# Performance work log

Hardware: AMD Instinct MI355X
Metric: run time of the kernel (lower is better)

The kernel has to match this reference:

```python
import math
import jax, jax.numpy as jnp
from jax import lax

D_MODEL = 1024
BATCH = 32
SEQ = 2048
DEPTH = 2
DEC_BATCH = 16
DEC_SEQ = 32
PAST_LEN = 4096

Q_BLOCK = 128
HEAD_DIM = 64
SB_WIDTH = D_MODEL // 2
SB_HEADS = SB_WIDTH // HEAD_DIM
SSM_WIDTH = D_MODEL // 4
SSM_GROUP = 16
SSM_GROUPS = SSM_WIDTH // SSM_GROUP
SSM_STATE = 64
RWKV_WIDTH = D_MODEL // 4
RWKV_HEADS = RWKV_WIDTH // HEAD_DIM
RWKV_LORA = 32
RWKV_SHIFT = 3 * RWKV_WIDTH + 2 * RWKV_LORA
MIX_WIDTH = SB_WIDTH + SSM_WIDTH + RWKV_WIDTH
IN_SPLITS = (SB_WIDTH, 2 * SB_WIDTH, 3 * SB_WIDTH, 4 * SB_WIDTH,
             4 * SB_WIDTH + SSM_WIDTH, 4 * SB_WIDTH + 2 * SSM_WIDTH,
             4 * SB_WIDTH + 2 * SSM_WIDTH + RWKV_SHIFT)
D_IN = IN_SPLITS[-1] + RWKV_WIDTH
RMS_EPS = 1e-6
GN_EPS = 64e-5
DECAY_SCALE = math.exp(-0.5)


def rms_norm(x, w):
    xf = x.astype(jnp.float32)
    return xf * lax.rsqrt(jnp.mean(xf * xf, axis=-1, keepdims=True) + RMS_EPS) * w.astype(jnp.float32)


def sb_block(qb, k, v, q_start):
    tq, tk = qb.shape[1], k.shape[1]
    z = jnp.einsum('bqhd,bkhd->bhqk', qb, k).astype(jnp.float32) * (HEAD_DIM ** -0.5)
    qpos = q_start + jnp.arange(tq)
    kpos = jnp.arange(tk)
    mask = kpos[None, :] < qpos[:, None]
    log_keep = jnp.where(mask, jax.nn.log_sigmoid(-z), 0.0)
    later = lax.cumsum(log_keep, axis=3, reverse=True) - log_keep
    a = jnp.where(mask, jnp.exp(jax.nn.log_sigmoid(z) + later), 0.0)
    return jnp.einsum('bhqk,bkhd->bqhd', a.astype(v.dtype), v)


def stick_breaking(q, k_all, v_all, q_start):
    lq = q.shape[1]
    outs = []
    for s in range(0, lq, Q_BLOCK):
        e = min(s + Q_BLOCK, lq)
        kend = q_start + e
        outs.append(sb_block(q[:, s:e], k_all[:, :kend], v_all[:, :kend], q_start + s))
    return jnp.concatenate(outs, axis=1)


def _complex_affine_combine(e1, e2):
    a1r, a1i, b1r, b1i = e1
    a2r, a2i, b2r, b2i = e2
    return (a1r * a2r - a1i * a2i, a1r * a2i + a1i * a2r,
            a2r * b1r - a2i * b1i + b2r, a2r * b1i + a2i * b1r + b2i)


def s5_branch(u, h0_re, h0_im, lam_re, lam_im, log_dt, b_re, b_im, c_re, c_im, d, w_glu, b_glu):
    f32 = jnp.float32
    bsz, l, _ = u.shape
    dt = jnp.exp(log_dt.astype(f32))[:, None]
    lr = jnp.minimum(lam_re.astype(f32), -1e-4)
    li = lam_im.astype(f32)
    er = jnp.exp(lr * dt)
    ar, ai = er * jnp.cos(li * dt), er * jnp.sin(li * dt)
    den = lr * lr + li * li
    fr = ((ar - 1.0) * lr + ai * li) / den
    fi = (ai * lr - (ar - 1.0) * li) / den
    br, bi = b_re.astype(f32), b_im.astype(f32)
    bbr = fr[..., None] * br - fi[..., None] * bi
    bbi = fr[..., None] * bi + fi[..., None] * br
    ug = u.astype(f32).reshape(bsz, l, SSM_GROUPS, SSM_GROUP)
    bu_r = jnp.einsum('blgc,gpc->blgp', ug, bbr)
    bu_i = jnp.einsum('blgc,gpc->blgp', ug, bbi)
    a_r = jnp.broadcast_to(ar, bu_r.shape)
    a_i = jnp.broadcast_to(ai, bu_r.shape)
    _, _, hr, hi = lax.associative_scan(_complex_affine_combine, (a_r, a_i, bu_r, bu_i), axis=1)
    if h0_re is not None:
        t = jnp.arange(1, l + 1, dtype=f32)[:, None, None]
        et = jnp.exp(lr * dt * t)
        p_r, p_i = et * jnp.cos(li * dt * t), et * jnp.sin(li * dt * t)
        h0r = h0_re.astype(f32)[:, None]
        h0i = h0_im.astype(f32)[:, None]
        hr = hr + p_r * h0r - p_i * h0i
        hi = hi + p_r * h0i + p_i * h0r
    y = (jnp.einsum('blgp,gcp->blgc', hr, c_re.astype(f32))
         - jnp.einsum('blgp,gcp->blgc', hi, c_im.astype(f32))
         + d.astype(f32) * ug)
    y = jax.nn.gelu(y.reshape(bsz, l, SSM_WIDTH))
    z = y @ w_glu.astype(f32) + b_glu.astype(f32)
    val, gate = jnp.split(z, 2, axis=-1)
    return val * jax.nn.sigmoid(gate), hr[:, -1], hi[:, -1]


def wkv7_scan(s0, r, decay, kt, v, kh, bh):
    def step(s, inp):
        r_t, w_t, k_t, v_t, kh_t, b_t = inp
        sa = jnp.einsum('bhvk,bhk->bhv', s, kh_t)
        s = s * w_t[:, :, None, :] - sa[..., None] * b_t[:, :, None, :] + v_t[..., None] * k_t[:, :, None, :]
        return s, jnp.einsum('bhvk,bhk->bhv', s, r_t)
    xs = tuple(jnp.moveaxis(t, 1, 0) for t in (r, decay, kt, v, kh, bh))
    s_final, ys = lax.scan(step, s0, xs)
    return jnp.moveaxis(ys, 0, 1), s_final


def rwkv7_branch(c_proj, prev_row, s0, mu, w0, w2, a0, a2, k_k, k_a, u_bonus, ln_w, ln_b):
    f32 = jnp.float32
    bsz, l, _ = c_proj.shape
    cp = c_proj.astype(f32)
    prev = jnp.zeros((bsz, 1, RWKV_SHIFT), f32) if prev_row is None else prev_row.astype(f32)[:, None]
    shifted = jnp.concatenate([prev, cp[:, :-1]], axis=1)
    xc = cp + mu.astype(f32) * (shifted - cp)
    r, k, v, w_lo, a_lo = jnp.split(
        xc, (RWKV_WIDTH, 2 * RWKV_WIDTH, 3 * RWKV_WIDTH, 3 * RWKV_WIDTH + RWKV_LORA), axis=-1)
    decay = jnp.exp(-DECAY_SCALE * jax.nn.sigmoid(w0.astype(f32) + jnp.tanh(w_lo) @ w2.astype(f32)))
    a = jax.nn.sigmoid(a0.astype(f32) + a_lo @ a2.astype(f32))
    hs = lambda t: t.reshape(bsz, l, RWKV_HEADS, HEAD_DIM)
    kk = hs(k * k_k.astype(f32))
    kh = kk * lax.rsqrt(jnp.sum(kk * kk, axis=-1, keepdims=True) + 1e-12)
    kt = hs(k * (1.0 + (a - 1.0) * k_a.astype(f32)))
    r, v, decay, a = hs(r), hs(v), hs(decay), hs(a)
    if s0 is None:
        s0 = jnp.zeros((bsz, RWKV_HEADS, HEAD_DIM, HEAD_DIM), f32)
    ys, s_final = wkv7_scan(s0.astype(f32), r, decay, kt, v, kh, a * kh)
    mean = jnp.mean(ys, axis=-1, keepdims=True)
    var = jnp.mean((ys - mean) ** 2, axis=-1, keepdims=True)
    y = ((ys - mean) * lax.rsqrt(var + GN_EPS)).reshape(bsz, l, RWKV_WIDTH) * ln_w.astype(f32) + ln_b.astype(f32)
    bonus = jnp.sum(r * kt * u_bonus.astype(f32), axis=-1, keepdims=True) * v
    y = y + bonus.reshape(bsz, l, RWKV_WIDTH)
    return y, s_final, cp[:, -1]


def mixer_layer(x, p, past):
    f32 = jnp.float32
    bsz, l, _ = x.shape
    h = rms_norm(x, p['norm_w']).astype(x.dtype)
    proj = h @ p['w_in']
    q, k, v, g_a, u, g_b, c_proj, g_c = jnp.split(proj, IN_SPLITS, axis=-1)
    heads = lambda t: t.reshape(bsz, l, SB_HEADS, HEAD_DIM)
    q = rms_norm(heads(q), p['q_norm_w']).astype(x.dtype)
    k = rms_norm(heads(k), p['k_norm_w']).astype(x.dtype)
    v = heads(v)
    if past is None:
        k_all, v_all, q_start = k, v, 0
        h0_re, h0_im, s0, prev_row = None, None, None, None
    else:
        k_all = jnp.concatenate([past['k'].astype(k.dtype), k], axis=1)
        v_all = jnp.concatenate([past['v'].astype(v.dtype), v], axis=1)
        q_start = past['k'].shape[1]
        h0_re, h0_im, s0, prev_row = past['ssm_re'], past['ssm_im'], past['wkv'], past['shift']
    y_a = stick_breaking(q, k_all, v_all, q_start).reshape(bsz, l, SB_WIDTH).astype(f32)
    y_a = y_a * jax.nn.silu(g_a.astype(f32))
    y_b, ssm_re, ssm_im = s5_branch(u, h0_re, h0_im, p['ssm_lambda_re'], p['ssm_lambda_im'], p['ssm_log_dt'],
                                    p['ssm_b_re'], p['ssm_b_im'], p['ssm_c_re'], p['ssm_c_im'], p['ssm_d'],
                                    p['ssm_w_glu'], p['ssm_b_glu'])
    y_b = y_b * jax.nn.silu(g_b.astype(f32))
    y_c, wkv, shift = rwkv7_branch(c_proj, prev_row, s0, p['rwkv_mu'], p['rwkv_w0'], p['rwkv_w2'],
                                   p['rwkv_a0'], p['rwkv_a2'], p['rwkv_k_k'], p['rwkv_k_a'], p['rwkv_u'],
                                   p['rwkv_ln_w'], p['rwkv_ln_b'])
    y_c = y_c * jax.nn.silu(g_c.astype(f32))
    mix = jnp.concatenate([y_a, y_b, y_c], axis=-1).astype(x.dtype)
    x_new = x + mix @ p['w_out']
    return x_new, (k, v, ssm_re, ssm_im, wkv, shift)


def setup_inputs(seed: int = 0) -> dict:
    key = jax.random.key(seed)
    keys = list(jax.random.split(key, 40))
    f32 = jnp.float32

    def nrm(shape, scale):
        return scale * jax.random.normal(keys.pop(), shape, f32)

    def unif(shape, lo, hi):
        return jax.random.uniform(keys.pop(), shape, f32, lo, hi)

    lam_im0 = math.pi * jnp.arange(SSM_STATE, dtype=f32)
    return {
        'x_prompt': nrm((BATCH, SEQ, D_MODEL), 1.0),
        'x_sample': nrm((DEC_BATCH, DEC_SEQ, D_MODEL), 1.0),
        'cache_k': nrm((DEPTH, DEC_BATCH, PAST_LEN, SB_HEADS, HEAD_DIM), 1.0),
        'cache_v': nrm((DEPTH, DEC_BATCH, PAST_LEN, SB_HEADS, HEAD_DIM), 1.0),
        'state_ssm_re': nrm((DEPTH, DEC_BATCH, SSM_GROUPS, SSM_STATE), 0.3),
        'state_ssm_im': nrm((DEPTH, DEC_BATCH, SSM_GROUPS, SSM_STATE), 0.3),
        'state_wkv': nrm((DEPTH, DEC_BATCH, RWKV_HEADS, HEAD_DIM, HEAD_DIM), 0.3),
        'state_shift': nrm((DEPTH, DEC_BATCH, RWKV_SHIFT), 1.0),
        'norm_w': 1.0 + nrm((DEPTH, D_MODEL), 0.01),
        'w_in': nrm((DEPTH, D_MODEL, D_IN), D_MODEL ** -0.5),
        'q_norm_w': 1.0 + nrm((DEPTH, HEAD_DIM), 0.01),
        'k_norm_w': 1.0 + nrm((DEPTH, HEAD_DIM), 0.01),
        'ssm_lambda_re': -0.5 + nrm((DEPTH, SSM_GROUPS, SSM_STATE), 0.01),
        'ssm_lambda_im': lam_im0 + nrm((DEPTH, SSM_GROUPS, SSM_STATE), 0.01),
        'ssm_log_dt': unif((DEPTH, SSM_GROUPS), math.log(1e-3), math.log(1e-1)),
        'ssm_b_re': nrm((DEPTH, SSM_GROUPS, SSM_STATE, SSM_GROUP), (2 * SSM_GROUP) ** -0.5),
        'ssm_b_im': nrm((DEPTH, SSM_GROUPS, SSM_STATE, SSM_GROUP), (2 * SSM_GROUP) ** -0.5),
        'ssm_c_re': nrm((DEPTH, SSM_GROUPS, SSM_GROUP, SSM_STATE), SSM_STATE ** -0.5),
        'ssm_c_im': nrm((DEPTH, SSM_GROUPS, SSM_GROUP, SSM_STATE), SSM_STATE ** -0.5),
        'ssm_d': nrm((DEPTH, SSM_GROUPS, SSM_GROUP), 1.0),
        'ssm_w_glu': nrm((DEPTH, SSM_WIDTH, 2 * SSM_WIDTH), SSM_WIDTH ** -0.5),
        'ssm_b_glu': nrm((DEPTH, 2 * SSM_WIDTH), 0.01),
        'rwkv_mu': unif((DEPTH, RWKV_SHIFT), 0.0, 1.0),
        'rwkv_w0': nrm((DEPTH, RWKV_WIDTH), 0.5),
        'rwkv_w2': nrm((DEPTH, RWKV_LORA, RWKV_WIDTH), RWKV_LORA ** -0.5),
        'rwkv_a0': nrm((DEPTH, RWKV_WIDTH), 0.1),
        'rwkv_a2': nrm((DEPTH, RWKV_LORA, RWKV_WIDTH), RWKV_LORA ** -0.5),
        'rwkv_k_k': 0.85 + nrm((DEPTH, RWKV_WIDTH), 0.01),
# ... rest of the reference not shown
```

## Files before the change

### kernel.hip

```cpp
#include <hip/hip_runtime.h>
#include <hip/hip_cooperative_groups.h>
#include <cstdio>
namespace cg = cooperative_groups;

#define PROBE_GEMM0 0
#define PROBE_MIX 0
#ifndef MULTI_LAUNCH
#define MULTI_LAUNCH 0
#endif

#define DI __device__ __forceinline__
typedef unsigned short bf16_t;
typedef short bf16x8 __attribute__((ext_vector_type(8)));
typedef float f32x16 __attribute__((ext_vector_type(16)));
typedef unsigned u32x4 __attribute__((ext_vector_type(4)));
typedef unsigned u32x2 __attribute__((ext_vector_type(2)));
#define MFMA(a, b, c) __builtin_amdgcn_mfma_f32_32x32x16_bf16((a), (b), (c), 0, 0, 0)

constexpr int NT = 512;
constexpr int NTOK_P = 65536, NTOK = 66048, D_IN = 3648;
constexpr int OFF_Q = 0, OFF_K = 512, OFF_V = 1024, OFF_GA = 1536, OFF_U = 2048, OFF_GB = 2304, OFF_C = 2560, OFF_GC = 3392;
constexpr size_t O_Y = 0, O_KP = 67633152, O_VP = 134742016, O_SREP = 201850880, O_SIMP = 201916416, O_WKVP = 201981952,
                 O_SHP = 203030528, O_KS = 203083776, O_VS = 203608064, O_SRES = 204132352, O_SIMS = 204165120,
                 O_WKVS = 204197888, O_SHS = 204722176, O_END = 204748800;
// ... 413 lines not shown
      const float sp = fmaxf(z[i], 0.f) + __logf(1.f + e);
      lk[i] = msk ? -sp : 0.f;
    }
    float suf = 0.f;
#pragma unroll
    for (int i = 15; i >= 0; --i) { lat[i] = suf; suf += lk[i]; }
    const float other = __shfl_xor(suf, 32);
    const float base = run + (h == 0 ? other : 0.f);
    float a[16];
#pragma unroll
    for (int i = 0; i < 16; ++i) {
      const bool msk = (!diag) || (16 * h + i < r);
      a[i] = msk ? __expf(z[i] + lk[i] + base + lat[i]) : 0.f;
    }
    run += suf + other;
    __builtin_amdgcn_wave_barrier();
#pragma unroll
    for (int s2 = 0; s2 < 2; ++s2) {
      u32x4 t; t.x = pk2(a[8 * s2], a[8 * s2 + 1]); t.y = pk2(a[8 * s2 + 2], a[8 * s2 + 3]); t.z = pk2(a[8 * s2 + 4], a[8 * s2 + 5]); t.w = pk2(a[8 * s2 + 6], a[8 * s2 + 7]);
      const bf16x8 pf = __builtin_bit_cast(bf16x8, t);
#pragma unroll
      for (int dt = 0; dt < 2; ++dt) {
        const bf16_t* vp = vl + (16 * h + 8 * s2) * VS + 32 * dt + r;
        bf16x8 vf;
#pragma unroll
        for (int j = 0; j < 8; ++j) vf[j] = (short)vp[j * VS];
        o[dt] = MFMA(vf, pf, o[dt]);
      }
    }
    __builtin_amdgcn_wave_barrier();
    if (__all(run < -104.f)) break;
  }
  const int tok = tq0 + r;
#pragma unroll
  for (int dt = 0; dt < 2; ++dt)
#pragma unroll
    for (int g = 0; g < 4; ++g) {
      const int d0 = 32 * dt + 8 * g + 4 * h;
      u32x2 ga = *(const u32x2*)(p.P + (size_t)tok * D_IN + OFF_GA + hd * 64 + d0);
      u32x2 ov;
      ov.x = pk2(o[dt][4 * g] * siluf_(bflo(ga.x)), o[dt][4 * g + 1] * siluf_(bfhi(ga.x)));
      ov.y = pk2(o[dt][4 * g + 2] * siluf_(bflo(ga.y)), o[dt][4 * g + 3] * siluf_(bfhi(ga.y)));
      *(u32x2*)(p.mix + (size_t)tok * 1024 + hd * 64 + d0) = ov;
    }
}

constexpr int S5_BU = 8192;
constexpr int S5_LDS = S5_BU + 8704 + 1024;
DI void s5_disc(const Params& p, int lg, int pi, float dt, float& ar, float& ai, float& fr, float& fi) {
  const float lr = fminf(p.lam_re[lg * 64 + pi], -1e-4f), li = p.lam_im[lg * 64 + pi];
  const float er = expf(lr * dt);
  ar = er * cosf(li * dt); ai = er * sinf(li * dt);
  const float den = lr * lr + li * li;
  fr = ((ar - 1.f) * lr + ai * li) / den; fi = (ai * lr - (ar - 1.f) * li) / den;
}
DI void s5_item(const Params& p, int layer, int item, char* lds) {
  float* BU = (float*)lds;
  char* Himg = lds + S5_BU;
  bf16_t* Ub = (bf16_t*)(lds + S5_BU + 8704);
  const int lane = TID & 63, r = lane & 31, h = lane >> 5;
  const int seq = item >> 4, g = item & 15;
  const bool sample = seq >= 32;
  const int b = sample ? seq - 32 : seq, L = sample ? 32 : 2048, tok0 = sample ? NTOK_P + b * 32 : b * 2048;
  const int lg = layer * 16 + g;
  const float dt = expf(p.log_dt[lg]);
  float ar, ai, fr_, fi_;
  s5_disc(p, lg, lane, dt, ar, ai, fr_, fi_);
  bf16x8 bbf[4];
#pragma unroll
  for (int half = 0; half < 2; ++half) {
    const int pi = 32 * half + r;
    float a_r, a_i, f_r, f_i;
    s5_disc(p, lg, pi, dt, a_r, a_i, f_r, f_i);
    const float* brp = p.b_re + ((size_t)lg * 64 + pi) * 16 + 8 * h;
    const float* bip = p.b_im + ((size_t)lg * 64 + pi) * 16 + 8 * h;
    float re[8], im[8];
#pragma unroll
    for (int j = 0; j < 8; ++j) { const float br = brp[j], bi = bip[j]; re[j] = f_r * br - f_i * bi; im[j] = f_r * bi + f_i * br; }
    u32x4 t0, t1;
    t0.x = pk2(re[0], re[1]); t0.y = pk2(re[2], re[3]); t0.z = pk2(re[4], re[5]); t0.w = pk2(re[6], re[7]);
    t1.x = pk2(im[0], im[1]); t1.y = pk2(im[2], im[3]); t1.z = pk2(im[4], im[5]); t1.w = pk2(im[6], im[7]);
    bbf[half] = __builtin_bit_cast(bf16x8, t0);
    bbf[2 + half] = __builtin_bit_cast(bf16x8, t1);
  }
  bf16x8 cf[8];
#pragma unroll
  for (int s = 0; s < 8; ++s) {
    u32x4 t; t.x = 0; t.y = 0; t.z = 0; t.w = 0;
    if (r < 16) {
      const int k0 = 16 * s + 8 * h;
      const float* src = (s < 4 ? p.c_re : p.c_im) + ((size_t)lg * 16 + r) * 64 + (k0 & 63);
      const float sg = s < 4 ? 1.f : -1.f;
      const float4 c0 = *(const float4*)src, c1 = *(const float4*)(src + 4);
      t.x = pk2(sg * c0.x, sg * c0.y); t.y = pk2(sg * c0.z, sg * c0.w); t.z = pk2(sg * c1.x, sg * c1.y); t.w = pk2(sg * c1.z, sg * c1.w);
    }
    cf[s] = __builtin_bit_cast(bf16x8, t);
  }
  const float dl = p.ssm_d[lg * 16 + (r & 15)];
  float hr = 0.f, hi = 0.f;
  if (sample) { hr = p.st_re[((size_t)(layer * 16 + b) * 16 + g) * 64 + lane]; hi = p.st_im[((size_t)(layer * 16 + b) * 16 + g) * 64 + lane]; }
  f32x16 zero;
#pragma unroll
  for (int i = 0; i < 16; ++i) zero[i] = 0.f;
  const bf16_t* upb = p.P + (size_t)(tok0 + r) * D_IN + OFF_U + g * 16 + 8 * h;
  bf16x8 uf = *(const bf16x8*)upb;
  for (int t0 = 0; t0 < L; t0 += 32) {
    const bf16x8 ucur = uf;
    if (t0 + 32 < L) uf = *(const bf16x8*)(upb + (size_t)(t0 + 32) * D_IN);
    *(bf16x8*)(Ub + r * 16 + 8 * h) = ucur;
    f32x16 d[4];
#pragma unroll
    for (int tile = 0; tile < 4; ++tile) d[tile] = MFMA(ucur, bbf[tile], zero);
#pragma unroll
    for (int hf = 0; hf < 2; ++hf) {
#pragma unroll
      for (int tile = 0; tile < 4; ++tile)
#pragma unroll
        for (int i = 0; i < 8; ++i) BU[((i & 3) + 8 * (i >> 2) + 4 * h) * 128 + 32 * tile + r] = d[tile][8 * hf + i];
      __builtin_amdgcn_wave_barrier();
#pragma unroll
      for (int tt = 0; tt < 16; ++tt) {
        const int t = 16 * hf + tt;
        const float bur = BU[tt * 128 + lane], bui = BU[tt * 128 + 64 + lane];
        const float nhr = ar * hr - ai * hi + bur, nhi = ar * hi + ai * hr + bui;
        hr = nhr; hi = nhi;
        *(bf16_t*)(Himg + t * 272 + lane * 2) = (bf16_t)f2bf(hr);
        *(bf16_t*)(Himg + t * 272 + 128 + lane * 2) = (bf16_t)f2bf(hi);
      }
      __builtin_amdgcn_wave_barrier();
    }
    f32x16 yacc = zero;
#pragma unroll
    for (int s = 0; s < 8; ++s) {
      const bf16x8 af = *(const bf16x8*)(Himg + r * 272 + s * 32 + h * 16);
      yacc = MFMA(af, cf[s], yacc);
    }
    if (r < 16) {
#pragma unroll
      for (int i = 0; i < 16; ++i) {
        const int t = (i & 3) + 8 * (i >> 2) + 4 * h;
        const float yv = yacc[i] + dl * bf2f(Ub[t * 16 + r]);
        const float gl = yv / (1.f + __expf(-1.5957691216f * (yv + 0.044715f * yv * yv * yv)));
        p.yb[(size_t)(tok0 + t0 + t) * 256 + g * 16 + r] = (bf16_t)f2bf(gl);
      }
    }
    __builtin_amdgcn_wave_barrier();
  }
  float* ore = p.out + (sample ? O_SRES : O_SREP) + ((size_t)(layer * (sample ? 16 : 32) + b) * 16 + g) * 64 + lane;
  float* oim = p.out + (sample ? O_SIMS : O_SIMP) + ((size_t)(layer * (sample ? 16 : 32) + b) * 16 + g) * 64 + lane;
  *ore = hr; *oim = hi;
}

DI void rwkv_item(const Params& p, int layer, int item, char* smem) {
  float* R = (float*)smem; float* W = R + 2048; float* KT = W + 2048; float* KH = KT + 2048; float* BB = KH + 2048;
  float* V = BB + 2048; float* Y = V + 2048; float* DSUM = Y + 2048; float* ASUM = DSUM + 2048; float* BON = ASUM + 2048;
  bf16_t* LORAb = (bf16_t*)(BON + 32);
  const int tid = TID, lane = tid & 63, wv = tid >> 6;
  const int seq = item >> 2, hd = item & 3;
  const bool sample = seq >= 32;
  const int b = sample ? seq - 32 : seq, L = sample ? 32 : 2048, tok0 = sample ? NTOK_P + b * 32 : b * 2048;
  const int cg_ = hd * 64 + lane;
  bf16x8 lb[2];
  {
    const int ll = (wv >> 1) & 1, nn = wv & 1, r_ = lane & 31, h_ = lane >> 5;
    const float* srcw = (ll ? p.a2 : p.w2) + (size_t)layer * 32 * 256 + hd * 64 + 32 * nn + r_;
#pragma unroll
    for (int s = 0; s < 2; ++s) {
      float t[8];
#pragma unroll
      for (int j = 0; j < 8; ++j) t[j] = srcw[(size_t)(16 * s + 8 * h_ + j) * 256];
      u32x4 u; u.x = pk2(t[0], t[1]); u.y = pk2(t[2], t[3]); u.z = pk2(t[4], t[5]); u.w = pk2(t[6], t[7]);
      lb[s] = __builtin_bit_cast(bf16x8, u);
    }
  }
  const float w0c = p.w0[layer * 256 + cg_], a0c = p.a0[layer * 256 + cg_], kkc = p.k_k[layer * 256 + cg_], kac = p.k_a[layer * 256 + cg_];
  const float ubc = p.u_bonus[layer * 256 + cg_], lnw = p.ln_w[layer * 256 + cg_], lnb = p.ln_b[layer * 256 + cg_];
  const float* mu = p.mu + layer * 832;
  const float mu_r = mu[cg_], mu_k = mu[256 + cg_], mu_v = mu[512 + cg_], mu_l = mu[768 + lane];
  const float* shp = p.st_shift + (size_t)(layer * 16 + b) * 832;
  const int row = tid >> 3, kq = tid & 7;
  f32x2 S[4];
  if (sample) {
    const float* sp = p.st_wkv + (((size_t)(layer * 16 + b) * 4 + hd) * 64 + row) * 64 + kq * 8;
#pragma unroll
    for (int j = 0; j < 4; ++j) { S[j].x = sp[2 * j]; S[j].y = sp[2 * j + 1]; }
  } else {
#pragma unroll
    for (int j = 0; j < 4; ++j) { S[j].x = 0.f; S[j].y = 0.f; }
  }
  bf16_t cr[4], ck[4], cv[4], cl[4], qr[4], qk[4], qv[4], ql[4], cgt[4];
#pragma unroll
  for (int i = 0; i < 4; ++i) {
    const bf16_t* cp = p.P + (size_t)(tok0 + wv + 8 * i) * D_IN + OFF_C;
    const bf16_t* pp = cp - D_IN;
    cr[i] = cp[cg_]; ck[i] = cp[256 + cg_]; cv[i] = cp[512 + cg_]; cl[i] = cp[768 + lane]; cgt[i] = cp[OFF_GC - OFF_C + cg_];
    qr[i] = pp[cg_]; qk[i] = pp[256 + cg_]; qv[i] = pp[512 + cg_]; ql[i] = pp[768 + lane];
  }
  for (int c0 = 0; c0 < L; c0 += 32) {
    float xr[4], xk[4], xv[4], gt[4];
#pragma unroll
    for (int i = 0; i < 4; ++i) {
      const int tl = wv + 8 * i;
      const bool first = (c0 + tl == 0);
      float pr, pk, pv, pl;
      if (first) {
        if (sample) { pr = shp[cg_]; pk = shp[256 + cg_]; pv = shp[512 + cg_]; pl = shp[768 + lane]; }
        else { pr = 0.f; pk = 0.f; pv = 0.f; pl = 0.f; }
      } else { pr = bf2f(qr[i]); pk = bf2f(qk[i]); pv = bf2f(qv[i]); pl = bf2f(ql[i]); }
      const float c_r = bf2f(cr[i]), c_k = bf2f(ck[i]), c_v = bf2f(cv[i]), c_l = bf2f(cl[i]);
      gt[i] = bf2f(cgt[i]);
      xr[i] = c_r + mu_r * (pr - c_r); xk[i] = c_k + mu_k * (pk - c_k); xv[i] = c_v + mu_v * (pv - c_v);
      const float xl = c_l + mu_l * (pl - c_l);
      LORAb[tl * 72 + lane] = (bf16_t)f2bf(lane < 32 ? fast_tanh(xl) : xl);
    }
    lds_barrier();
    if (c0 + 32 < L) {
#pragma unroll
      for (int i = 0; i < 4; ++i) {
        const bf16_t* cp = p.P + (size_t)(tok0 + c0 + 32 + wv + 8 * i) * D_IN + OFF_C;
        const bf16_t* pp = cp - D_IN;
        cr[i] = cp[cg_]; ck[i] = cp[256 + cg_]; cv[i] = cp[512 + cg_]; cl[i] = cp[768 + lane]; cgt[i] = cp[OFF_GC - OFF_C + cg_];
        qr[i] = pp[cg_]; qk[i] = pp[256 + cg_]; qv[i] = pp[512 + cg_]; ql[i] = pp[768 + lane];
      }
    }
    if (wv < 4) {
      const int r_ = lane & 31, h_ = lane >> 5, ll = wv >> 1, nn = wv & 1;
      f32x16 dacc;
#pragma unroll
      for (int i = 0; i < 16; ++i) dacc[i] = 0.f;
#pragma unroll
      for (int s = 0; s < 2; ++s) {
        const bf16x8 af = *(const bf16x8*)((const char*)LORAb + r_ * 144 + ll * 64 + s * 32 + h_ * 16);
        dacc = MFMA(af, lb[s], dacc);
      }
      float* dst = (ll ? ASUM : DSUM) + 32 * nn + r_;
#pragma unroll
      for (int i = 0; i < 16; ++i) dst[((i & 3) + 8 * (i >> 2) + 4 * h_) * 64] = dacc[i];
    }
    lds_barrier();
#pragma unroll
    for (int i = 0; i < 4; ++i) {
      const int tl = wv + 8 * i;
      const float dsum = w0c + DSUM[tl * 64 + lane], asum = a0c + ASUM[tl * 64 + lane];
      const float dec = __expf(-0.6065306597f * sigmoidf_(dsum));
      const float a = sigmoidf_(asum);
      const float kk = xk[i] * kkc;
      const float ss = wave_sum(kk * kk);
      const float kh = kk * rsqrtf(ss + 1e-12f);
      const float kt = xk[i] * (1.f + (a - 1.f) * kac);
      const float bon = wave_sum(xr[i] * kt * ubc);
      R[tl * 64 + lane] = xr[i]; W[tl * 64 + lane] = dec; KT[tl * 64 + lane] = kt; KH[tl * 64 + lane] = kh; BB[tl * 64 + lane] = a * kh; V[tl * 64 + lane] = xv[i];
      if (lane == 0) BON[tl] = bon;
    }
    lds_barrier();
    float ykeep[4];
    float4 nkh0, nkh1, nw0, nw1, nb0, nb1, nk0, nk1, nr0, nr1; float nvv;
    {
      const int o = kq * 8;
      nkh0 = *(const float4*)(KH + o); nkh1 = *(const float4*)(KH + o + 4); nw0 = *(const float4*)(W + o); nw1 = *(const float4*)(W + o + 4);
      nb0 = *(const float4*)(BB + o); nb1 = *(const float4*)(BB + o + 4); nk0 = *(const float4*)(KT + o); nk1 = *(const float4*)(KT + o + 4);
      nr0 = *(const float4*)(R + o); nr1 = *(const float4*)(R + o + 4); nvv = V[row];
    }
#pragma unroll
    for (int q = 0; q < 4; ++q) {
      ykeep[q] = 0.f;
#pragma unroll
      for (int e = 0; e < 8; ++e) {
        const int tl = q * 8 + e;
        const float4 kh0 = nkh0, kh1 = nkh1, w0_ = nw0, w1_ = nw1, b0 = nb0, b1 = nb1, k0 = nk0, k1 = nk1, r0 = nr0, r1 = nr1;
        const float vv = nvv;
        if (tl < 31) {
          const int o = (tl + 1) * 64 + kq * 8;
          nkh0 = *(const float4*)(KH + o); nkh1 = *(const float4*)(KH + o + 4); nw0 = *(const float4*)(W + o); nw1 = *(const float4*)(W + o + 4);
          nb0 = *(const float4*)(BB + o); nb1 = *(const float4*)(BB + o + 4); nk0 = *(const float4*)(KT + o); nk1 = *(const float4*)(KT + o + 4);
          nr0 = *(const float4*)(R + o); nr1 = *(const float4*)(R + o + 4); nvv = V[(tl + 1) * 64 + row];
        }
        const f32x2 khv[4] = {{kh0.x, kh0.y}, {kh0.z, kh0.w}, {kh1.x, kh1.y}, {kh1.z, kh1.w}};
        const f32x2 wvv[4] = {{w0_.x, w0_.y}, {w0_.z, w0_.w}, {w1_.x, w1_.y}, {w1_.z, w1_.w}};
        const f32x2 bv[4] = {{b0.x, b0.y}, {b0.z, b0.w}, {b1.x, b1.y}, {b1.z, b1.w}};
        const f32x2 kv[4] = {{k0.x, k0.y}, {k0.z, k0.w}, {k1.x, k1.y}, {k1.z, k1.w}};
        const f32x2 rv[4] = {{r0.x, r0.y}, {r0.z, r0.w}, {r1.x, r1.y}, {r1.z, r1.w}};
        const f32x2 vv2 = {vv, vv};
        f32x2 m[4];
#pragma unroll
        for (int j = 0; j < 4; ++j) m[j] = fma2(S[j], wvv[j], vv2 * kv[j]);
        f32x2 sa2 = fma2(S[1], khv[1], S[0] * khv[0]), sb2 = fma2(S[3], khv[3], S[2] * khv[2]);
        sa2 += sb2;
        const float sa = sum8(sa2.x + sa2.y);
        const f32x2 nsa = {-sa, -sa};
#pragma unroll
        for (int j = 0; j < 4; ++j) S[j] = fma2(nsa, bv[j], m[j]);
        f32x2 y2 = fma2(S[1], rv[1], S[0] * rv[0]), y3 = fma2(S[3], rv[3], S[2] * rv[2]);
        y2 += y3;
        const float yv = sum8(y2.x + y2.y);
        ykeep[q] = (e == kq) ? yv : ykeep[q];
      }
    }
#pragma unroll
    for (int q = 0; q < 4; ++q) Y[(q * 8 + kq) * 64 + row] = ykeep[q];
    lds_barrier();
#pragma unroll
    for (int i = 0; i < 4; ++i) {
      const int tl = wv + 8 * i;
      const int tok = tok0 + c0 + tl;
      const float y = Y[tl * 64 + lane];
      const float mean = wave_sum(y) * (1.f / 64.f);
      const float msq = wave_sum(y * y) * (1.f / 64.f);
      const float d = y - mean;
      const float var = fmaxf(msq - mean * mean, 0.f);
      float yn = d * rsqrtf(var + 64e-5f) * lnw + lnb;
      yn += BON[tl] * V[tl * 64 + lane];
      p.mix[(size_t)tok * 1024 + 768 + cg_] = (bf16_t)f2bf(yn * siluf_(gt[i]));
    }
  }
  lds_barrier();
  float* so = p.out + (sample ? O_WKVS : O_WKVP) + (((size_t)(layer * (sample ? 16 : 32) + b) * 4 + hd) * 64 + row) * 64 + kq * 8;
  *(float4*)so = make_float4(S[0].x, S[0].y, S[1].x, S[1].y);
  *(float4*)(so + 4) = make_float4(S[2].x, S[2].y, S[3].x, S[3].y);
}

constexpr int ATT_LDS0 = 6 * S5_LDS;
DI void phase_mixers(const Params& p, int layer, char* smem, int cofs) {
  const int G = GDIM, bid = BID, half = G / 2;
  const int tid = TID, wv = tid >> 6, lane = tid & 63;
  if (bid < half) {
    for (int item = bid; item < 128; item += half) rwkv_item(p, layer, item, smem);
  } else {
    const int j = bid - half, nb2 = G - half;
    for (int item = 128 + j; item < 192; item += nb2) rwkv_item(p, layer, item, smem);
    if (wv < 6) { for (int it = j * 6 + wv; it < 768; it += nb2 * 6) s5_item(p, layer, it, smem + wv * S5_LDS); }
  }
  unsigned* ctr = p.counters + layer + cofs;
  bf16_t* vl = (bf16_t*)(smem + ATT_LDS0) + wv * (32 * VS);
  while (true) {
    int it = 0;
    if (lane == 0) it = (int)atomicAdd(ctr, 1u);
    it = __builtin_amdgcn_readfirstlane(it);
    if (it >= 16512) break;
    attn_item(p, layer, it, vl);
  }
}

__global__ void __launch_bounds__(NT) mega(Params p) {
  __shared__ __attribute__((aligned(16))) char smem[SMEM_BYTES];
  cg::grid_group grid = cg::this_grid();
  phase_weights(p, smem);
  phase_norm(p, 0);
  grid.sync();
  for (int layer = 0; layer < 2; ++layer) {
    gemm_phase<0>(p, layer, smem);
    grid.sync();
#if PROBE_GEMM0
    gemm_phase<0>(p, layer, smem);
    grid.sync();
#endif
    phase_mixers(p, layer, smem, 0);
    grid.sync();
#if PROBE_MIX
    phase_mixers(p, layer, smem, 2);
    grid.sync();
#endif
    gemm_phase<1>(p, layer, smem);
    grid.sync();
    gemm_phase<2>(p, layer, smem);
    if (layer == 0) grid.sync();
  }
}

#if MULTI_LAUNCH
template <int PH>
__global__ void __launch_bounds__(NT) phase_kernel(Params p, int layer) {
  __shared__ __attribute__((aligned(16))) char smem[SMEM_BYTES];
  if (PH == 0) { phase_weights(p, smem); }
  else if (PH == 1) phase_norm(p, layer);
  else if (PH == 2) gemm_phase<0>(p, layer, smem);
  else if (PH == 3) phase_mixers(p, layer, smem, 0);
  else if (PH == 4) gemm_phase<1>(p, layer, smem);
  else gemm_phase<2>(p, layer, smem);
}
#endif

extern "C" void kernel_launch(void* const* d_in, const int* in_sizes, int n_in, void* d_out, int out_size, void* d_ws, size_t ws_size, hipStream_t stream) {
  Params p{};
  const float** f = (const float**)&p;
  for (int i = 0; i < 33; ++i) f[i] = (const float*)d_in[i];
  p.out = (float*)d_out;
  char* ws = (char*)d_ws;
  size_t off = 0;
  auto take = [&](size_t bytes) { char* q = ws + off; off += (bytes + 255) & ~(size_t)255; return q; };
  p.WinT = (bf16_t*)take((size_t)2 * 3648 * 1024 * 2);
  p.WoutT = (bf16_t*)take((size_t)2 * 1024 * 1024 * 2);
  p.WgluT = (bf16_t*)take((size_t)2 * 512 * 256 * 2);
  p.hbf = (bf16_t*)take((size_t)NTOK * 1024 * 2);
  p.P = (bf16_t*)take((size_t)NTOK * D_IN * 2);
  p.mix = (bf16_t*)take((size_t)NTOK * 1024 * 2);
  p.yb = (bf16_t*)take((size_t)NTOK * 256 * 2);
  p.counters = (unsigned*)take(256);
  p.ssq = (float*)take((size_t)NTOK * 4);
  if (off > ws_size || (size_t)out_size != O_END || n_in != 33) fprintf(stderr, "kernel_launch: unexpected sizes ws=%zu need=%zu out=%d n_in=%d\n", ws_size, off, out_size, n_in);
#if MULTI_LAUNCH
  const int G = 256;
  phase_kernel<0><<<G, NT, 0, stream>>>(p, 0);
  for (int layer = 0; layer < 2; ++layer) {
    phase_kernel<1><<<G, NT, 0, stream>>>(p, layer);
    phase_kernel<2><<<G, NT, 0, stream>>>(p, layer);
    phase_kernel<3><<<G, NT, 0, stream>>>(p, layer);
    phase_kernel<4><<<G, NT, 0, stream>>>(p, layer);
    phase_kernel<5><<<G, NT, 0, stream>>>(p, layer);
  }
#else
  static int grid_blocks = 0;
  if (!grid_blocks) {
    int dev = 0, cus = 0, per_cu = 0;
    hipGetDevice(&dev);
    hipDeviceGetAttribute(&cus, hipDeviceAttributeMultiprocessorCount, dev);
    hipOccupancyMaxActiveBlocksPerMultiprocessor(&per_cu, mega, NT, 0);
    if (per_cu < 1) per_cu = 1;
    grid_blocks = cus * per_cu;
  }
  void* args[] = {&p};
  hipError_t e = hipLaunchCooperativeKernel((void*)mega, dim3(grid_blocks), dim3(NT), args, 0, stream);
  if (e != hipSuccess) fprintf(stderr, "cooperative launch failed: %s (grid %d)\n", hipGetErrorString(e), grid_blocks);
#endif
}
```

Baseline: 3.808 ms.

## Warp-specialize RWKV chunk loop into recurrence and pre/post waves with double buffering

Splits the RWKV workgroup into four waves that run the serial WKV state recurrence, each holding two state rows, and four waves that do the projections, LoRA MFMA, normalisation and output for adjacent chunks. The LDS operand and Y buffers are double-buffered so the pre/post work for chunks c-1 and c+1 overlaps the recurrence on chunk c, with fewer block-wide barriers per chunk. The intent is to take elementwise and global-memory latency off the serial recurrence's critical path. In exchange it uses more LDS and registers per wave, and halves the number of threads working on the recurrence.

```diff
diff --git a/kernel.hip b/kernel.hip
--- a/kernel.hip
+++ b/kernel.hip
@@ -589,171 +589,200 @@
 }
 
 DI void rwkv_item(const Params& p, int layer, int item, char* smem) {
-  float* R = (float*)smem; float* W = R + 2048; float* KT = W + 2048; float* KH = KT + 2048; float* BB = KH + 2048;
-  float* V = BB + 2048; float* Y = V + 2048; float* DSUM = Y + 2048; float* ASUM = DSUM + 2048; float* BON = ASUM + 2048;
-  bf16_t* LORAb = (bf16_t*)(BON + 32);
+  constexpr int SETF = 6 * 2048;
+  float* SET0 = (float*)smem;
+  float* YB = SET0 + 2 * SETF;
+  char* PW = (char*)(YB + 2 * 2048);
   const int tid = TID, lane = tid & 63, wv = tid >> 6;
   const int seq = item >> 2, hd = item & 3;
   const bool sample = seq >= 32;
   const int b = sample ? seq - 32 : seq, L = sample ? 32 : 2048, tok0 = sample ? NTOK_P + b * 32 : b * 2048;
-  const int cg_ = hd * 64 + lane;
-  bf16x8 lb[2];
-  {
-    const int ll = (wv >> 1) & 1, nn = wv & 1, r_ = lane & 31, h_ = lane >> 5;
-    const float* srcw = (ll ? p.a2 : p.w2) + (size_t)layer * 32 * 256 + hd * 64 + 32 * nn + r_;
-#pragma unroll
-    for (int s = 0; s < 2; ++s) {
-      float t[8];
-#pragma unroll
-      for (int j = 0; j < 8; ++j) t[j] = srcw[(size_t)(16 * s + 8 * h_ + j) * 256];
-      u32x4 u; u.x = pk2(t[0], t[1]); u.y = pk2(t[2], t[3]); u.z = pk2(t[4], t[5]); u.w = pk2(t[6], t[7]);
-      lb[s] = __builtin_bit_cast(bf16x8, u);
-    }
-  }
-  const float w0c = p.w0[layer * 256 + cg_], a0c = p.a0[layer * 256 + cg_], kkc = p.k_k[layer * 256 + cg_], kac = p.k_a[layer * 256 + cg_];
-  const float ubc = p.u_bonus[layer * 256 + cg_], lnw = p.ln_w[layer * 256 + cg_], lnb = p.ln_b[layer * 256 + cg_];
-  const float* mu = p.mu + layer * 832;
-  const float mu_r = mu[cg_], mu_k = mu[256 + cg_], mu_v = mu[512 + cg_], mu_l = mu[768 + lane];
-  const float* shp = p.st_shift + (size_t)(layer * 16 + b) * 832;
-  const int row = tid >> 3, kq = tid & 7;
-  f32x2 S[4];
-  if (sample) {
-    const float* sp = p.st_wkv + (((size_t)(layer * 16 + b) * 4 + hd) * 64 + row) * 64 + kq * 8;
-#pragma unroll
-    for (int j = 0; j < 4; ++j) { S[j].x = sp[2 * j]; S[j].y = sp[2 * j + 1]; }
+  const int nch = L >> 5;
+  if (wv < 4) {
+    const int rp = tid >> 3, kq = tid & 7;
+    f32x2 S0[4], S1[4];
+    if (sample) {
+      const float* sp = p.st_wkv + (((size_t)(layer * 16 + b) * 4 + hd) * 64 + rp) * 64 + kq * 8;
+#pragma unroll
+      for (int j = 0; j < 4; ++j) { S0[j].x = sp[2 * j]; S0[j].y = sp[2 * j + 1]; S1[j].x = sp[2048 + 2 * j]; S1[j].y = sp[2048 + 2 * j + 1]; }
+    } else {
+#pragma unroll
+      for (int j = 0; j < 4; ++j) { S0[j].x = 0.f; S0[j].y = 0.f; S1[j].x = 0.f; S1[j].y = 0.f; }
+    }
+    lds_barrier();
+    for (int c = 0; c < nch; ++c) {
+      const float* R = SET0 + (c & 1) * SETF; const float* W = R + 2048; const float* KT = W + 2048; const float* KH = KT + 2048;
+      const float* BB = KH + 2048; const float* V = BB + 2048;
+      float* Y = YB + (c & 1) * 2048;
+      float yk0[4], yk1[4];
+      float4 nkh0, nkh1, nw0, nw1, nb0, nb1, nk0, nk1, nr0, nr1; float nv0, nv1;
+      {
+        const int o = kq * 8;
+        nkh0 = *(const float4*)(KH + o); nkh1 = *(const float4*)(KH + o + 4); nw0 = *(const float4*)(W + o); nw1 = *(const float4*)(W + o + 4);
+        nb0 = *(const float4*)(BB + o); nb1 = *(const float4*)(BB + o + 4); nk0 = *(const float4*)(KT + o); nk1 = *(const float4*)(KT + o + 4);
+        nr0 = *(const float4*)(R + o); nr1 = *(const float4*)(R + o + 4); nv0 = V[rp]; nv1 = V[rp + 32];
+      }
+#pragma unroll
+      for (int q = 0; q < 4; ++q) {
+        yk0[q] = 0.f; yk1[q] = 0.f;
+#pragma unroll
+        for (int e = 0; e < 8; ++e) {
+          const int tl = q * 8 + e;
+          const float4 kh0 = nkh0, kh1 = nkh1, w0_ = nw0, w1_ = nw1, b0 = nb0, b1 = nb1, k0 = nk0, k1 = nk1, r0 = nr0, r1 = nr1;
+          const float va = nv0, vb = nv1;
+          if (tl < 31) {
+            const int o = (tl + 1) * 64 + kq * 8;
+            nkh0 = *(const float4*)(KH + o); nkh1 = *(const float4*)(KH + o + 4); nw0 = *(const float4*)(W + o); nw1 = *(const float4*)(W + o + 4);
+            nb0 = *(const float4*)(BB + o); nb1 = *(const float4*)(BB + o + 4); nk0 = *(const float4*)(KT + o); nk1 = *(const float4*)(KT + o + 4);
+            nr0 = *(const float4*)(R + o); nr1 = *(const float4*)(R + o + 4); nv0 = V[(tl + 1) * 64 + rp]; nv1 = V[(tl + 1) * 64 + rp + 32];
+          }
+          const f32x2 khv[4] = {{kh0.x, kh0.y}, {kh0.z, kh0.w}, {kh1.x, kh1.y}, {kh1.z, kh1.w}};
+          const f32x2 wvv[4] = {{w0_.x, w0_.y}, {w0_.z, w0_.w}, {w1_.x, w1_.y}, {w1_.z, w1_.w}};
+          const f32x2 bv[4] = {{b0.x, b0.y}, {b0.z, b0.w}, {b1.x, b1.y}, {b1.z, b1.w}};
+          const f32x2 kv[4] = {{k0.x, k0.y}, {k0.z, k0.w}, {k1.x, k1.y}, {k1.z, k1.w}};
+          const f32x2 rv[4] = {{r0.x, r0.y}, {r0.z, r0.w}, {r1.x, r1.y}, {r1.z, r1.w}};
+          const f32x2 va2 = {va, va}, vb2 = {vb, vb};
+          f32x2 ma[4], mb[4];
+#pragma unroll
+          for (int j = 0; j < 4; ++j) { ma[j] = fma2(S0[j], wvv[j], va2 * kv[j]); mb[j] = fma2(S1[j], wvv[j], vb2 * kv[j]); }
+          f32x2 sa2 = fma2(S0[1], khv[1], S0[0] * khv[0]) + fma2(S0[3], khv[3], S0[2] * khv[2]);
+          f32x2 sb2 = fma2(S1[1], khv[1], S1[0] * khv[0]) + fma2(S1[3], khv[3], S1[2] * khv[2]);
+          const float sa = sum8(sa2.x + sa2.y), sb = sum8(sb2.x + sb2.y);
+          const f32x2 nsa = {-sa, -sa}, nsb = {-sb, -sb};
+#pragma unroll
+          for (int j = 0; j < 4; ++j) { S0[j] = fma2(nsa, bv[j], ma[j]); S1[j] = fma2(nsb, bv[j], mb[j]); }
+          f32x2 ya2 = fma2(S0[1], rv[1], S0[0] * rv[0]) + fma2(S0[3], rv[3], S0[2] * rv[2]);
+          f32x2 yb2 = fma2(S1[1], rv[1], S1[0] * rv[0]) + fma2(S1[3], rv[3], S1[2] * rv[2]);
+          const float ya = sum8(ya2.x + ya2.y), ybv = sum8(yb2.x + yb2.y);
+          yk0[q] = (e == kq) ? ya : yk0[q];
+          yk1[q] = (e == kq) ? ybv : yk1[q];
+        }
+      }
+#pragma unroll
+      for (int q = 0; q < 4; ++q) { Y[(q * 8 + kq) * 64 + rp] = yk0[q]; Y[(q * 8 + kq) * 64 + rp + 32] = yk1[q]; }
+      lds_barrier();
+    }
+    float* so = p.out + (sample ? O_WKVS : O_WKVP) + (((size_t)(layer * (sample ? 16 : 32) + b) * 4 + hd) * 64 + rp) * 64 + kq * 8;
+    *(float4*)so = make_float4(S0[0].x, S0[0].y, S0[1].x, S0[1].y);
+    *(float4*)(so + 4) = make_float4(S0[2].x, S0[2].y, S0[3].x, S0[3].y);
+    *(float4*)(so + 2048) = make_float4(S1[0].x, S1[0].y, S1[1].x, S1[1].y);
+    *(float4*)(so + 2052) = make_float4(S1[2].x, S1[2].y, S1[3].x, S1[3].y);
   } else {
-#pragma unroll
-    for (int j = 0; j < 4; ++j) { S[j].x = 0.f; S[j].y = 0.f; }
-  }
-  bf16_t cr[4], ck[4], cv[4], cl[4], qr[4], qk[4], qv[4], ql[4], cgt[4];
-#pragma unroll
-  for (int i = 0; i < 4; ++i) {
-    const bf16_t* cp = p.P + (size_t)(tok0 + wv + 8 * i) * D_IN + OFF_C;
-    const bf16_t* pp = cp - D_IN;
-    cr[i] = cp[cg_]; ck[i] = cp[256 + cg_]; cv[i] = cp[512 + cg_]; cl[i] = cp[768 + lane]; cgt[i] = cp[OFF_GC - OFF_C + cg_];
-    qr[i] = pp[cg_]; qk[i] = pp[256 + cg_]; qv[i] = pp[512 + cg_]; ql[i] = pp[768 + lane];
-  }
-  for (int c0 = 0; c0 < L; c0 += 32) {
-    float xr[4], xk[4], xv[4], gt[4];
-#pragma unroll
-    for (int i = 0; i < 4; ++i) {
-      const int tl = wv + 8 * i;
-      const bool first = (c0 + tl == 0);
+    const int pw = wv - 4, r_ = lane & 31, h_ = lane >> 5;
+    const int cg_ = hd * 64 + lane;
+    bf16_t* LORAb = (bf16_t*)(PW + pw * 5248);
+    float* DSA = (float*)(PW + pw * 5248 + 1152);
+    bf16x8 lb[2][2][2];
+#pragma unroll
+    for (int ll = 0; ll < 2; ++ll)
+#pragma unroll
+      for (int nn = 0; nn < 2; ++nn) {
+        const float* srcw = (ll ? p.a2 : p.w2) + (size_t)layer * 32 * 256 + hd * 64 + 32 * nn + r_;
+#pragma unroll
+        for (int s = 0; s < 2; ++s) {
+          float t[8];
+#pragma unroll
+          for (int j = 0; j < 8; ++j) t[j] = srcw[(size_t)(16 * s + 8 * h_ + j) * 256];
+          u32x4 u; u.x = pk2(t[0], t[1]); u.y = pk2(t[2], t[3]); u.z = pk2(t[4], t[5]); u.w = pk2(t[6], t[7]);
+          lb[ll][nn][s] = __builtin_bit_cast(bf16x8, u);
+        }
+      }
+    const float w0c = p.w0[layer * 256 + cg_], a0c = p.a0[layer * 256 + cg_], kkc = p.k_k[layer * 256 + cg_], kac = p.k_a[layer * 256 + cg_];
+    const float ubc = p.u_bonus[layer * 256 + cg_], lnw = p.ln_w[layer * 256 + cg_], lnb = p.ln_b[layer * 256 + cg_];
+    const float* mu = p.mu + layer * 832;
+    const float mu_r = mu[cg_], mu_k = mu[256 + cg_], mu_v = mu[512 + cg_], mu_l = mu[768 + lane];
+    const float* shp = p.st_shift + (size_t)(layer * 16 + b) * 832;
+    auto pre = [&](int c, float (&xvk)[8], float (&bonk)[8], float (&gtk)[8]) {
+      float* R = SET0 + (c & 1) * SETF; float* W = R + 2048; float* KT = W + 2048; float* KH = KT + 2048; float* BB = KH + 2048; float* V = BB + 2048;
+      const bf16_t* base = p.P + (size_t)(tok0 + c * 32 + 8 * pw) * D_IN + OFF_C;
+      bf16_t cr[8], ck[8], cv[8], cl[8], cgt[8];
+#pragma unroll
+      for (int i = 0; i < 8; ++i) {
+        const bf16_t* cp = base + (size_t)i * D_IN;
+        cr[i] = cp[cg_]; ck[i] = cp[256 + cg_]; cv[i] = cp[512 + cg_]; cl[i] = cp[768 + lane]; cgt[i] = cp[OFF_GC - OFF_C + cg_];
+      }
       float pr, pk, pv, pl;
-      if (first) {
+      if (c * 32 + 8 * pw == 0) {
         if (sample) { pr = shp[cg_]; pk = shp[256 + cg_]; pv = shp[512 + cg_]; pl = shp[768 + lane]; }
         else { pr = 0.f; pk = 0.f; pv = 0.f; pl = 0.f; }
-      } else { pr = bf2f(qr[i]); pk = bf2f(qk[i]); pv = bf2f(qv[i]); pl = bf2f(ql[i]); }
-      const float c_r = bf2f(cr[i]), c_k = bf2f(ck[i]), c_v = bf2f(cv[i]), c_l = bf2f(cl[i]);
-      gt[i] = bf2f(cgt[i]);
-      xr[i] = c_r + mu_r * (pr - c_r); xk[i] = c_k + mu_k * (pk - c_k); xv[i] = c_v + mu_v * (pv - c_v);
-      const float xl = c_l + mu_l * (pl - c_l);
-      LORAb[tl * 72 + lane] = (bf16_t)f2bf(lane < 32 ? fast_tanh(xl) : xl);
-    }
+      } else {
+        const bf16_t* pp = base - D_IN;
+        pr = bf2f(pp[cg_]); pk = bf2f(pp[256 + cg_]); pv = bf2f(pp[512 + cg_]); pl = bf2f(pp[768 + lane]);
+      }
+      float xr_[8], xk_[8];
+#pragma unroll
+      for (int i = 0; i < 8; ++i) {
+        const float c_r = bf2f(cr[i]), c_k = bf2f(ck[i]), c_v = bf2f(cv[i]), c_l = bf2f(cl[i]);
+        xr_[i] = c_r + mu_r * (pr - c_r); xk_[i] = c_k + mu_k * (pk - c_k); xvk[i] = c_v + mu_v * (pv - c_v);
+        const float xl = c_l + mu_l * (pl - c_l);
+        pr = c_r; pk = c_k; pv = c_v; pl = c_l;
+        gtk[i] = bf2f(cgt[i]);
+        LORAb[i * 72 + lane] = (bf16_t)f2bf(lane < 32 ? fast_tanh(xl) : xl);
+      }
+      __builtin_amdgcn_wave_barrier();
+#pragma unroll
+      for (int ll = 0; ll < 2; ++ll) {
+        const bf16x8 af0 = *(const bf16x8*)((const char*)LORAb + (r_ & 7) * 144 + ll * 64 + h_ * 16);
+        const bf16x8 af1 = *(const bf16x8*)((const char*)LORAb + (r_ & 7) * 144 + ll * 64 + 32 + h_ * 16);
+#pragma unroll
+        for (int nn = 0; nn < 2; ++nn) {
+          f32x16 dacc;
+#pragma unroll
+          for (int i = 0; i < 16; ++i) dacc[i] = 0.f;
+          dacc = MFMA(af0, lb[ll][nn][0], dacc);
+          dacc = MFMA(af1, lb[ll][nn][1], dacc);
+#pragma unroll
+          for (int i = 0; i < 4; ++i) DSA[ll * 512 + (i + 4 * h_) * 64 + 32 * nn + r_] = dacc[i];
+        }
+      }
+      __builtin_amdgcn_wave_barrier();
+#pragma unroll
+      for (int i = 0; i < 8; ++i) {
+        const int tl = 8 * pw + i;
+        const float dsum = w0c + DSA[i * 64 + lane], asum = a0c + DSA[512 + i * 64 + lane];
+        const float dec = __expf(-0.6065306597f * sigmoidf_(dsum));
+        const float a = sigmoidf_(asum);
+        const float kk = xk_[i] * kkc;
+        const float ss = wave_sum(kk * kk);
+        const float kh = kk * rsqrtf(ss + 1e-12f);
+        const float kt = xk_[i] * (1.f + (a - 1.f) * kac);
+        bonk[i] = wave_sum(xr_[i] * kt * ubc);
+        R[tl * 64 + lane] = xr_[i]; W[tl * 64 + lane] = dec; KT[tl * 64 + lane] = kt; KH[tl * 64 + lane] = kh; BB[tl * 64 + lane] = a * kh; V[tl * 64 + lane] = xvk[i];
+      }
+      __builtin_amdgcn_wave_barrier();
+    };
+    auto post = [&](int c, const float (&xvk)[8], const float (&bonk)[8], const float (&gtk)[8]) {
+      const float* Y = YB + (c & 1) * 2048;
+#pragma unroll
+      for (int i = 0; i < 8; ++i) {
+        const int tl = 8 * pw + i;
+        const float y = Y[tl * 64 + lane];
+        const float mean = wave_sum(y) * (1.f / 64.f);
+        const float msq = wave_sum(y * y) * (1.f / 64.f);
+        const float var = fmaxf(msq - mean * mean, 0.f);
+        float yn = (y - mean) * rsqrtf(var + 64e-5f) * lnw + lnb;
+        yn += bonk[i] * xvk[i];
+        p.mix[(size_t)(tok0 + c * 32 + tl) * 1024 + 768 + cg_] = (bf16_t)f2bf(yn * siluf_(gtk[i]));
+      }
+    };
+    float xvA[8], bonA[8], gtA[8], xvB[8], bonB[8], gtB[8];
+#pragma unroll
+    for (int i = 0; i < 8; ++i) { xvB[i] = 0.f; bonB[i] = 0.f; gtB[i] = 0.f; }
+    pre(0, xvA, bonA, gtA);
     lds_barrier();
-    if (c0 + 32 < L) {
-#pragma unroll
-      for (int i = 0; i < 4; ++i) {
-        const bf16_t* cp = p.P + (size_t)(tok0 + c0 + 32 + wv + 8 * i) * D_IN + OFF_C;
-        const bf16_t* pp = cp - D_IN;
-        cr[i] = cp[cg_]; ck[i] = cp[256 + cg_]; cv[i] = cp[512 + cg_]; cl[i] = cp[768 + lane]; cgt[i] = cp[OFF_GC - OFF_C + cg_];
-        qr[i] = pp[cg_]; qk[i] = pp[256 + cg_]; qv[i] = pp[512 + cg_]; ql[i] = pp[768 + lane];
-      }
-    }
-    if (wv < 4) {
-      const int r_ = lane & 31, h_ = lane >> 5, ll = wv >> 1, nn = wv & 1;
-      f32x16 dacc;
-#pragma unroll
-      for (int i = 0; i < 16; ++i) dacc[i] = 0.f;
-#pragma unroll
-      for (int s = 0; s < 2; ++s) {
-        const bf16x8 af = *(const bf16x8*)((const char*)LORAb + r_ * 144 + ll * 64 + s * 32 + h_ * 16);
-        dacc = MFMA(af, lb[s], dacc);
-      }
-      float* dst = (ll ? ASUM : DSUM) + 32 * nn + r_;
-#pragma unroll
-      for (int i = 0; i < 16; ++i) dst[((i & 3) + 8 * (i >> 2) + 4 * h_) * 64] = dacc[i];
-    }
-    lds_barrier();
-#pragma unroll
-    for (int i = 0; i < 4; ++i) {
-      const int tl = wv + 8 * i;
-      const float dsum = w0c + DSUM[tl * 64 + lane], asum = a0c + ASUM[tl * 64 + lane];
-      const float dec = __expf(-0.6065306597f * sigmoidf_(dsum));
-      const float a = sigmoidf_(asum);
-      const float kk = xk[i] * kkc;
-      const float ss = wave_sum(kk * kk);
-      const float kh = kk * rsqrtf(ss + 1e-12f);
-      const float kt = xk[i] * (1.f + (a - 1.f) * kac);
-      const float bon = wave_sum(xr[i] * kt * ubc);
-      R[tl * 64 + lane] = xr[i]; W[tl * 64 + lane] = dec; KT[tl * 64 + lane] = kt; KH[tl * 64 + lane] = kh; BB[tl * 64 + lane] = a * kh; V[tl * 64 + lane] = xv[i];
-      if (lane == 0) BON[tl] = bon;
-    }
-    lds_barrier();
-    float ykeep[4];
-    float4 nkh0, nkh1, nw0, nw1, nb0, nb1, nk0, nk1, nr0, nr1; float nvv;
-    {
-      const int o = kq * 8;
-      nkh0 = *(const float4*)(KH + o); nkh1 = *(const float4*)(KH + o + 4); nw0 = *(const float4*)(W + o); nw1 = *(const float4*)(W + o + 4);
-      nb0 = *(const float4*)(BB + o); nb1 = *(const float4*)(BB + o + 4); nk0 = *(const float4*)(KT + o); nk1 = *(const float4*)(KT + o + 4);
-      nr0 = *(const float4*)(R + o); nr1 = *(const float4*)(R + o + 4); nvv = V[row];
-    }
-#pragma unroll
-    for (int q = 0; q < 4; ++q) {
-      ykeep[q] = 0.f;
-#pragma unroll
-      for (int e = 0; e < 8; ++e) {
-        const int tl = q * 8 + e;
-        const float4 kh0 = nkh0, kh1 = nkh1, w0_ = nw0, w1_ = nw1, b0 = nb0, b1 = nb1, k0 = nk0, k1 = nk1, r0 = nr0, r1 = nr1;
-        const float vv = nvv;
-        if (tl < 31) {
-          const int o = (tl + 1) * 64 + kq * 8;
-          nkh0 = *(const float4*)(KH + o); nkh1 = *(const float4*)(KH + o + 4); nw0 = *(const float4*)(W + o); nw1 = *(const float4*)(W + o + 4);
-          nb0 = *(const float4*)(BB + o); nb1 = *(const float4*)(BB + o + 4); nk0 = *(const float4*)(KT + o); nk1 = *(const float4*)(KT + o + 4);
-          nr0 = *(const float4*)(R + o); nr1 = *(const float4*)(R + o + 4); nvv = V[(tl + 1) * 64 + row];
-        }
-        const f32x2 khv[4] = {{kh0.x, kh0.y}, {kh0.z, kh0.w}, {kh1.x, kh1.y}, {kh1.z, kh1.w}};
-        const f32x2 wvv[4] = {{w0_.x, w0_.y}, {w0_.z, w0_.w}, {w1_.x, w1_.y}, {w1_.z, w1_.w}};
-        const f32x2 bv[4] = {{b0.x, b0.y}, {b0.z, b0.w}, {b1.x, b1.y}, {b1.z, b1.w}};
-        const f32x2 kv[4] = {{k0.x, k0.y}, {k0.z, k0.w}, {k1.x, k1.y}, {k1.z, k1.w}};
-        const f32x2 rv[4] = {{r0.x, r0.y}, {r0.z, r0.w}, {r1.x, r1.y}, {r1.z, r1.w}};
-        const f32x2 vv2 = {vv, vv};
-        f32x2 m[4];
-#pragma unroll
-        for (int j = 0; j < 4; ++j) m[j] = fma2(S[j], wvv[j], vv2 * kv[j]);
-        f32x2 sa2 = fma2(S[1], khv[1], S[0] * khv[0]), sb2 = fma2(S[3], khv[3], S[2] * khv[2]);
-        sa2 += sb2;
-        const float sa = sum8(sa2.x + sa2.y);
-        const f32x2 nsa = {-sa, -sa};
-#pragma unroll
-        for (int j = 0; j < 4; ++j) S[j] = fma2(nsa, bv[j], m[j]);
-        f32x2 y2 = fma2(S[1], rv[1], S[0] * rv[0]), y3 = fma2(S[3], rv[3], S[2] * rv[2]);
-        y2 += y3;
-        const float yv = sum8(y2.x + y2.y);
-        ykeep[q] = (e == kq) ? yv : ykeep[q];
-      }
-    }
-#pragma unroll
-    for (int q = 0; q < 4; ++q) Y[(q * 8 + kq) * 64 + row] = ykeep[q];
-    lds_barrier();
-#pragma unroll
-    for (int i = 0; i < 4; ++i) {
-      const int tl = wv + 8 * i;
-      const int tok = tok0 + c0 + tl;
-      const float y = Y[tl * 64 + lane];
-      const float mean = wave_sum(y) * (1.f / 64.f);
-      const float msq = wave_sum(y * y) * (1.f / 64.f);
-      const float d = y - mean;
-      const float var = fmaxf(msq - mean * mean, 0.f);
-      float yn = d * rsqrtf(var + 64e-5f) * lnw + lnb;
-      yn += BON[tl] * V[tl * 64 + lane];
-      p.mix[(size_t)tok * 1024 + 768 + cg_] = (bf16_t)f2bf(yn * siluf_(gt[i]));
-    }
+    for (int c = 0; c < nch; c += 2) {
+      if (c >= 1) post(c - 1, xvB, bonB, gtB);
+      if (c + 1 < nch) pre(c + 1, xvB, bonB, gtB);
+      lds_barrier();
+      if (c + 1 < nch) {
+        post(c, xvA, bonA, gtA);
+        if (c + 2 < nch) pre(c + 2, xvA, bonA, gtA);
+        lds_barrier();
+      }
+    }
+    if ((nch - 1) & 1) post(nch - 1, xvB, bonB, gtB); else post(nch - 1, xvA, bonA, gtA);
   }
   lds_barrier();
-  float* so = p.out + (sample ? O_WKVS : O_WKVP) + (((size_t)(layer * (sample ? 16 : 32) + b) * 4 + hd) * 64 + row) * 64 + kq * 8;
-  *(float4*)so = make_float4(S[0].x, S[0].y, S[1].x, S[1].y);
-  *(float4*)(so + 4) = make_float4(S[2].x, S[2].y, S[3].x, S[3].y);
 }
 
 constexpr int ATT_LDS0 = 6 * S5_LDS;
```

Result: faster. 3.576 ms (-6.1%).
